# Kernel tuning notes

Measured on AMD Instinct MI355X. Metric: run time of the kernel, lower is better.

Reference implementation:

```python
"""Hybrid bidirectional encoder block (Hymba-style parallel head groups).

One trunk layer, applied with shared weights to two request groups:
  x_prompt (BATCH, SEQ, D_MODEL), p_prompt (DEPTH, BATCH, SEQ, 256)
  x_sample (DEC_BATCH, DEC_SEQ, D_MODEL), p_sample (DEPTH, DEC_BATCH, DEC_SEQ, 256)
Returns (y_prompt (BATCH, SEQ, D_MODEL), y_sample (DEC_BATCH, DEC_SEQ, D_MODEL)).

Layer:
  n  = RMSNorm(h)
  one combined input projection -> columns split among
     group A: GQA (8 q heads, 2 kv heads), per-head RMS q/k norm, 2-D axial rotary,
              bidirectional, swept in 128-query blocks
     group B: 2-D neighbourhood attention (8 heads), min(8,ROWS) x 16 clamped window,
              key/value rows gathered per query grid row, learned 2-D relative bias
  per-group output RMSNorm, concat, one output projection, residual add
  gated MLP with centred depthwise conv (width 3) on the up-projection, residual add
  per-layer input embedding: h += sigmoid(RMSNorm(h) W_g) * (p[i] W_ple)
  final RMSNorm
"""
import math
import jax, jax.numpy as jnp
from jax import lax
import numpy as np

D_MODEL = 1024
BATCH = 32
SEQ = 2048
DEPTH = 1
DEC_BATCH = 4
DEC_SEQ = 4096

HEAD_DIM = 64
N_Q_A = 8
N_KV_A = 2
GROUP_A = N_Q_A // N_KV_A
N_HEADS_B = 8
WIDTH_A = N_Q_A * HEAD_DIM
WIDTH_B = N_HEADS_B * HEAD_DIM
MIX_WIDTH = WIDTH_A + WIDTH_B
KV_WIDTH_A = N_KV_A * HEAD_DIM
IN_PROJ_WIDTH = WIDTH_A + 2 * KV_WIDTH_A + 3 * WIDTH_B
Q_BLOCK = 128
GRID_W = 64
ROPE_AXIS_DIM = HEAD_DIM // 2
ROPE_THETA = 10000.0
NA_KH = 8
NA_KW = 16
D_FF = 2816
CONV_W = 3
PLE_DIM = 256
EPS = 1e-6


def _rmsnorm(x, g):
    x32 = x.astype(jnp.float32)
    y = x32 * lax.rsqrt(jnp.mean(x32 * x32, axis=-1, keepdims=True) + EPS)
    return (y * g.astype(jnp.float32)).astype(x.dtype)


def _rope_tables(seq):
    t = jnp.arange(seq)
    row = (t // GRID_W).astype(jnp.float32)
    col = (t % GRID_W).astype(jnp.float32)
    freqs = ROPE_THETA ** (-jnp.arange(0, ROPE_AXIS_DIM, 2, dtype=jnp.float32) / ROPE_AXIS_DIM)
    ang_r = row[:, None] * freqs[None]
    ang_c = col[:, None] * freqs[None]
    return jnp.cos(ang_r), jnp.sin(ang_r), jnp.cos(ang_c), jnp.sin(ang_c)


def _rotate(x, cos, sin):
    cos = cos[None, :, None, :].astype(x.dtype)
    sin = sin[None, :, None, :].astype(x.dtype)
    x1, x2 = jnp.split(x, 2, axis=-1)
    return jnp.concatenate([x1 * cos - x2 * sin, x2 * cos + x1 * sin], axis=-1)


def _axial_rope(x, tables):
    cos_r, sin_r, cos_c, sin_c = tables
    xr, xc = x[..., :ROPE_AXIS_DIM], x[..., ROPE_AXIS_DIM:]
    return jnp.concatenate([_rotate(xr, cos_r, sin_r), _rotate(xc, cos_c, sin_c)], axis=-1)


def _gqa_blocked(q, k, v):
    b, s, _, dh = q.shape
    nb = s // Q_BLOCK
    scale = 1.0 / math.sqrt(dh)
    qb = q.reshape(b, nb, Q_BLOCK, N_KV_A, GROUP_A, dh).transpose(1, 0, 2, 3, 4, 5)

    def block(qblk):
        sc = jnp.einsum('bqkgd,bskd->bkgqs', qblk, k, preferred_element_type=jnp.float32) * scale
        p = jax.nn.softmax(sc, axis=-1).astype(v.dtype)
        return jnp.einsum('bkgqs,bskd->bqkgd', p, v)

    o = lax.map(block, qb)
    return o.transpose(1, 0, 2, 3, 4, 5).reshape(b, s, WIDTH_A)


def _neighbourhood_attention(q, k, v, rpb):
    b, s, h, dh = q.shape
    rows = s // GRID_W
    kh = min(NA_KH, rows)
    scale = 1.0 / math.sqrt(dh)
    qg = q.reshape(b, rows, GRID_W, h, dh)
    kg = k.reshape(b, rows, GRID_W, h, dh)
    vg = v.reshape(b, rows, GRID_W, h, dh)
    r_idx = jnp.arange(rows)
    r_start = jnp.clip(r_idx - kh // 2, 0, rows - kh)
    c = jnp.arange(GRID_W)
    c_start = jnp.clip(c - NA_KW // 2, 0, GRID_W - NA_KW)
    kc = c
    col_ok = (kc[None, :] >= c_start[:, None]) & (kc[None, :] < c_start[:, None] + NA_KW)
    dc_idx = jnp.clip(kc[None, :] - c[:, None] + NA_KW - 1, 0, 2 * NA_KW - 2)
    rpb_c = rpb[:, :, dc_idx].astype(jnp.float32)

    def row_fn(args):
        r, r0, q_row = args
        k_strip = lax.dynamic_slice_in_dim(kg, r0, kh, axis=1)
        v_strip = lax.dynamic_slice_in_dim(vg, r0, kh, axis=1)
        dr_idx = r0 + jnp.arange(kh) - r + NA_KH - 1
        bias = rpb_c[:, dr_idx].transpose(0, 2, 1, 3)
        sc = jnp.einsum('bqhd,bikhd->bhqik', q_row, k_strip,
                        preferred_element_type=jnp.float32) * scale + bias[None]
        sc = jnp.where(col_ok[None, None, :, None, :], sc, -jnp.inf)
        p = jax.nn.softmax(sc.reshape(b, h, GRID_W, kh * GRID_W), axis=-1)
        p = p.reshape(b, h, GRID_W, kh, GRID_W).astype(v.dtype)
        return jnp.einsum('bhqik,bikhd->bqhd', p, v_strip)

    o = lax.map(row_fn, (r_idx, r_start, qg.transpose(1, 0, 2, 3, 4)))
    return o.transpose(1, 0, 2, 3, 4).reshape(b, s, WIDTH_B)


def _dwconv_centred(u, w, bias):
    up = jnp.pad(u, ((0, 0), (1, 1), (0, 0)))
    return up[:, :-2] * w[0] + up[:, 1:-1] * w[1] + up[:, 2:] * w[2] + bias


def _trunk(x, p, attn_norm, w_in, q_norm_a, k_norm_a, rpb_b, out_norm_a, out_norm_b,
           w_out, ffn_norm, w_up, conv_w, conv_b, w_down, ple_norm, w_ple_gate, w_ple,
           final_norm):
    b, s, _ = x.shape
    tables = _rope_tables(s)
    h = x
    for i in range(DEPTH):
        n = _rmsnorm(h, attn_norm[i])
        proj = n @ w_in[i]
        splits = np.cumsum([WIDTH_A, KV_WIDTH_A, KV_WIDTH_A, WIDTH_B, WIDTH_B])
        qa, ka, va, qb, kb, vb = jnp.split(proj, splits, axis=-1)
        qa = _rmsnorm(qa.reshape(b, s, N_Q_A, HEAD_DIM), q_norm_a[i])
        ka = _rmsnorm(ka.reshape(b, s, N_KV_A, HEAD_DIM), k_norm_a[i])
        va = va.reshape(b, s, N_KV_A, HEAD_DIM)
        qa = _axial_rope(qa, tables)
        ka = _axial_rope(ka, tables)
        out_a = _gqa_blocked(qa, ka, va)
        out_b = _neighbourhood_attention(qb.reshape(b, s, N_HEADS_B, HEAD_DIM),
                                         kb.reshape(b, s, N_HEADS_B, HEAD_DIM),
                                         vb.reshape(b, s, N_HEADS_B, HEAD_DIM), rpb_b[i])
        mixed = jnp.concatenate([_rmsnorm(out_a, out_norm_a[i]),
                                 _rmsnorm(out_b, out_norm_b[i])], axis=-1)
        h = h + mixed @ w_out[i]
        n2 = _rmsnorm(h, ffn_norm[i])
        u = _dwconv_centred(n2 @ w_up[i], conv_w[i], conv_b[i])
        a, g = jnp.split(u, 2, axis=-1)
        h = h + (a * jax.nn.gelu(g, approximate=True)) @ w_down[i]
        gate = jax.nn.sigmoid(_rmsnorm(h, ple_norm[i]) @ w_ple_gate[i])
        h = h + gate * (p[i] @ w_ple[i])
    return _rmsnorm(h, final_norm)


def setup_inputs(seed: int = 0) -> dict:
    key = jax.random.key(seed)
    ks = jax.random.split(key, 24)
    f32 = jnp.float32

    def nrm(k, shape, scale):
        return jax.random.normal(k, shape, f32) * scale

    def gain(k, shape):
        return 1.0 + 0.05 * jax.random.normal(k, shape, f32)

    return {
        "x_prompt": nrm(ks[0], (BATCH, SEQ, D_MODEL), 1.0),
        "x_sample": nrm(ks[1], (DEC_BATCH, DEC_SEQ, D_MODEL), 1.0),
        "p_prompt": nrm(ks[2], (DEPTH, BATCH, SEQ, PLE_DIM), 1.0),
        "p_sample": nrm(ks[3], (DEPTH, DEC_BATCH, DEC_SEQ, PLE_DIM), 1.0),
        "attn_norm": gain(ks[4], (DEPTH, D_MODEL)),
        "w_in": nrm(ks[5], (DEPTH, D_MODEL, IN_PROJ_WIDTH), D_MODEL ** -0.5),
        "q_norm_a": gain(ks[6], (DEPTH, HEAD_DIM)),
        "k_norm_a": gain(ks[7], (DEPTH, HEAD_DIM)),
        "rpb_b": nrm(ks[8], (DEPTH, N_HEADS_B, 2 * NA_KH - 1, 2 * NA_KW - 1), 0.1),
        "out_norm_a": gain(ks[9], (DEPTH, WIDTH_A)),
        "out_norm_b": gain(ks[10], (DEPTH, WIDTH_B)),
        "w_out": nrm(ks[11], (DEPTH, MIX_WIDTH, D_MODEL), MIX_WIDTH ** -0.5),
        "ffn_norm": gain(ks[12], (DEPTH, D_MODEL)),
        "w_up": nrm(ks[13], (DEPTH, D_MODEL, 2 * D_FF), D_MODEL ** -0.5),
        "conv_w": nrm(ks[14], (DEPTH, CONV_W, 2 * D_FF), CONV_W ** -0.5),
        "conv_b": nrm(ks[15], (DEPTH, 2 * D_FF), 0.02),
        "w_down": nrm(ks[16], (DEPTH, D_FF, D_MODEL), D_FF ** -0.5),
        "ple_norm": gain(ks[17], (DEPTH, D_MODEL)),
        "w_ple_gate": nrm(ks[18], (DEPTH, D_MODEL, D_MODEL), D_MODEL ** -0.5),
        "w_ple": nrm(ks[19], (DEPTH, PLE_DIM, D_MODEL), PLE_DIM ** -0.5),
        "final_norm": gain(ks[20], (D_MODEL,)),
    }


def reference(x_prompt, x_sample, p_prompt, p_sample, attn_norm, w_in, q_norm_a, k_norm_a,
              rpb_b, out_norm_a, out_norm_b, w_out, ffn_norm, w_up, conv_w, conv_b, w_down,
              ple_norm, w_ple_gate, w_ple, final_norm):
    y_prompt = _trunk(x_prompt, p_prompt, attn_norm, w_in, q_norm_a, k_norm_a, rpb_b,
                      out_norm_a, out_norm_b, w_out, ffn_norm, w_up, conv_w, conv_b, w_down,
                      ple_norm, w_ple_gate, w_ple, final_norm)
    y_sample = _trunk(x_sample, p_sample, attn_norm, w_in, q_norm_a, k_norm_a, rpb_b,
                      out_norm_a, out_norm_b, w_out, ffn_norm, w_up, conv_w, conv_b, w_down,
                      ple_norm, w_ple_gate, w_ple, final_norm)
    return (y_prompt, y_sample)
```

## Files before the change

### kernel.hip

```cpp
#include <hip/hip_cooperative_groups.h>
#include <hip/hip_runtime.h>
#include <cstdio>
#include <cstdint>
namespace pg8 {
#define PG8_LAS __attribute__((address_space(3)))
typedef unsigned short bf16_t;
typedef short bf16x8 __attribute__((ext_vector_type(8)));
typedef float f32x4 __attribute__((ext_vector_type(4)));
typedef unsigned u32x4 __attribute__((ext_vector_type(4)));
constexpr int BM = 256, BK = 64, HALF = 128, HTB = HALF * BK * 2  , STAGE_BYTES = 8 * HTB, NXCD = 8, WGM = 8;

__host__ __device__ __forceinline__ int lds_byte(int r, int c) { const int st = (r >> 4) * 2 + (c >> 5), rr = r & 15, cc = c & 31, ob = rr * 64 + cc * 2; return st * 1024 + (ob ^ (((ob >> 9) & 1) << 5)); }
__host__ __device__ __forceinline__ void stage_rc(int b, int& R, int& C) { const int st = b / 1024, sb = b % 1024, swz = sb ^ (((sb >> 9) & 1) << 5); R = (st >> 1) * 16 + swz / 64; C = (st & 1) * 32 + (swz % 64) / 2; }
__host__ __device__ __forceinline__ int perm32(int rho) { const int n = rho >> 4, i = rho & 15; return 8 * (i >> 2) + 4 * n + (i & 3); }

struct Unit { int pm, pn; };
struct Gemm { const bf16_t* A; const bf16_t* Bt; int M, N, K; size_t a_tstep; };

struct StaticOrder {
    int nM, nN, nwg, G, c;
    __host__ __device__ void init(int M, int N, int G_, int c_) { nM = M / BM; nN = N / BM; nwg = nM * nN; G = G_; c = c_; }
    __host__ __device__ bool next(int i, Unit& u) const {
        const long L = (long)i * G + c; if (L >= nwg) return false;
        int wgid = (int)L; { const int q = nwg / NXCD, r = nwg % NXCD, xcd = wgid % NXCD, off = wgid / NXCD; wgid = (xcd < r ? xcd * (q + 1) : r * (q + 1) + (xcd - r) * q) + off; }
// ... 119 lines not shown
                s += __shfl_xor(s, 16); s += __shfl_xor(s, 32);
                if (fq == 0) f32_atomic_add(ssq + row, s); }
    }
};
struct EpiGate {
    static constexpr bool PERM = true, AFTER_DRAIN = false, MIDSCALE = false, FULL = false;
    const bf16_t* hin; const bf16_t* E; bf16_t* hout; const float* ssq_in; float* ssq_out;
    __device__ __forceinline__ void operator()(const f32x4 (&acc)[2][2][4][2], const Unit& u, int wr, int wc, int fr, int fq) const {
        const int row0 = u.pm * BM + wr * 64 + fr, col0 = u.pn * BM + wc * 32 + 8 * fq;
#pragma unroll
        for (int ai = 0; ai < 2; ++ai)
#pragma unroll
            for (int m = 0; m < 4; ++m) { const int row = row0 + ai * HALF + m * 16;
                const bf16_t* bp = hin + (size_t)row * 1024 + col0; const bf16_t* ep = E + (size_t)row * 1024 + col0; bf16_t* hp = hout + (size_t)row * 1024 + col0; float s = 0.f;
                const float rs = __builtin_amdgcn_rsqf(ssq_in[row] * (1.0f / 1024.0f) + RMS_EPS) * -1.4426950408889634f;
#pragma unroll
                for (int bj = 0; bj < 2; ++bj) { const u32x4 bw = *(const u32x4*)(bp + bj * HALF), ew = *(const u32x4*)(ep + bj * HALF);
                    const f32x4 b0 = (f32x4){bf_lo(bw.x), bf_hi(bw.x), bf_lo(bw.y), bf_hi(bw.y)}, b1 = (f32x4){bf_lo(bw.z), bf_hi(bw.z), bf_lo(bw.w), bf_hi(bw.w)};
                    const f32x4 e0 = (f32x4){bf_lo(ew.x), bf_hi(ew.x), bf_lo(ew.y), bf_hi(ew.y)}, e1 = (f32x4){bf_lo(ew.z), bf_hi(ew.z), bf_lo(ew.w), bf_hi(ew.w)};
                    f32x4 v0, v1;
#pragma unroll
                    for (int k = 0; k < 4; ++k) { const float g0 = __builtin_amdgcn_rcpf(1.0f + __builtin_amdgcn_exp2f(acc[ai][bj][m][0][k] * rs)), g1 = __builtin_amdgcn_rcpf(1.0f + __builtin_amdgcn_exp2f(acc[ai][bj][m][1][k] * rs));
                        v0[k] = b0[k] + g0 * e0[k]; v1[k] = b1[k] + g1 * e1[k]; }
                    *(u32x4*)(hp + bj * HALF) = pack8(v0, v1); s += sumsq8(v0, v1); }
                s += __shfl_xor(s, 16); s += __shfl_xor(s, 32);
                if (fq == 0) f32_atomic_add(ssq_out + row, s); }
    }
};

#define PG8_DPPF(oldv, srcv, ctrl, bc) __builtin_bit_cast(float, __builtin_amdgcn_update_dpp(__builtin_bit_cast(int, (float)(oldv)), __builtin_bit_cast(int, (float)(srcv)), (ctrl), 0xf, 0xf, (bc)))
struct EpiConvGate {
    static constexpr bool PERM = true, AFTER_DRAIN = false, MIDSCALE = false, FULL = true;
    bf16_t* ACT; const float* ssq; const float* cw; const float* cb; int Mrows; int dff;
    template <bool MASKED> __device__ __forceinline__ void conv(const f32x4 (&acc)[2][2][4][2], const PG8_LAS float* X, int wr, int rbase, int gbase, int col, int cbase, unsigned voff) const {
#pragma unroll
        for (int n = 0; n < 2; ++n) {
            f32x4 w[2][4];
#pragma unroll
            for (int bj = 0; bj < 2; ++bj) {
#pragma unroll
                for (int k = 0; k < 3; ++k) w[bj][k] = *(const f32x4*)((const char*)(cw + (size_t)k * 2 * dff + bj * dff + 4 * n) + voff);
                w[bj][3] = *(const f32x4*)((const char*)(cb + bj * dff + 4 * n) + voff); }
#pragma unroll
            for (int ai = 0; ai < 2; ++ai) { const int sg = 2 * ai + wr; const int slotP = (sg > 0) ? (sg - 1) * 2 + 1 : 8, slotN = (sg < 3) ? (sg + 1) * 2 : 8;
                f32x4 saved[2], haloN[2];
#pragma unroll
                for (int bj = 0; bj < 2; ++bj) { saved[bj] = *(const PG8_LAS f32x4*)(X + slotP * 256 + bj * HALF + col + 4 * n); haloN[bj] = *(const PG8_LAS f32x4*)(X + slotN * 256 + bj * HALF + col + 4 * n); }
#pragma unroll
                for (int m = 0; m < 4; ++m) { const int r = rbase + ai * HALF + m * 16, g = gbase + r;
                    float hp = 1.f, hn = 1.f;
                    if constexpr (MASKED) { const int S = (g < 65536) ? 2048 : 4096; const int t = g & (S - 1); hp = (t != 0) ? 1.f : 0.f; hn = (t != S - 1) ? 1.f : 0.f; }
                    f32x4 y[2];
#pragma unroll
                    for (int bj = 0; bj < 2; ++bj) { const f32x4 cur = acc[ai][bj][m][n]; const f32x4 nx = (m < 3) ? acc[ai][bj][m < 3 ? m + 1 : 3][n] : haloN[bj];
#pragma unroll
                        for (int i = 0; i < 4; ++i) {
                            float pin = PG8_DPPF(PG8_DPPF(0.f, saved[bj][i], 0x121, true), cur[i], 0x111, false);
                            float nin = PG8_DPPF(PG8_DPPF(0.f, nx[i], 0x12f, true), cur[i], 0x101, false);
                            if constexpr (MASKED) { pin *= hp; nin *= hn; }
                            y[bj][i] = (w[bj][1][i] * cur[i] + w[bj][3][i]) + (w[bj][0][i] * pin + w[bj][2][i] * nin); }
                        saved[bj] = cur; }
                    float o[4];
#pragma unroll
                    for (int i = 0; i < 4; ++i) { const float a = y[0][i], gg = y[1][i];
                        const float z = -2.302208198f * (gg + 0.044715f * gg * gg * gg);
                        o[i] = a * gg * __builtin_amdgcn_rcpf(1.0f + __builtin_amdgcn_exp2f(z)); }
                    u32x2 pk; pk.x = cvt_pk_bf16(o[0], o[1]); pk.y = cvt_pk_bf16(o[2], o[3]);
                    if (r >= 1 && r <= 254 && g < Mrows) *(u32x2*)(ACT + (size_t)g * dff + cbase + 4 * n) = pk;
                    __builtin_amdgcn_sched_barrier(0); } } }
    }
    __device__ __forceinline__ void full(f32x4 (&acc)[2][2][4][2], const Unit& u, int wr_, int wc_, int fr_, int fq_, PG8_LAS unsigned char* lds, int tid_) const {
        int tid = tid_; asm volatile("" : "+v"(tid));
        const int wid = __builtin_amdgcn_readfirstlane(tid >> 6), lane = tid & 63, wr = wid >> 2, wc = wid & 3, fr = lane & 15, fq = lane >> 4; (void)wr_; (void)wc_; (void)fr_; (void)fq_;
        const int gbase = u.pm * 254 - 1, rbase = wr * 64 + fr, col = wc * 32 + 8 * fq, cbase = u.pn * HALF + col;
        const unsigned voff = (unsigned)cbase * 4u;
        PG8_LAS float* X = (PG8_LAS float*)(lds + STAGE_BYTES);
#pragma unroll
        for (int ai = 0; ai < 2; ++ai)
#pragma unroll
            for (int m = 0; m < 4; ++m) { const int g = gbase + rbase + ai * HALF + m * 16; const int gc = g < 0 ? 0 : (g >= Mrows ? Mrows - 1 : g);
                const float rs = __builtin_amdgcn_rsqf(ssq[gc] * (1.0f / 1024.0f) + RMS_EPS);
#pragma unroll
                for (int bj = 0; bj < 2; ++bj)
#pragma unroll
                    for (int n = 0; n < 2; ++n) { acc[ai][bj][m][n] *= rs; asm volatile("" : "+v"(acc[ai][bj][m][n])); }
                __builtin_amdgcn_sched_barrier(0); }
        if (tid < 64) *(PG8_LAS f32x4*)(X + 8 * 256 + tid * 4) = (f32x4){0.f, 0.f, 0.f, 0.f};
        if (fr == 0) {
#pragma unroll
            for (int ai = 0; ai < 2; ++ai)
#pragma unroll
                for (int bj = 0; bj < 2; ++bj)
#pragma unroll
                    for (int n = 0; n < 2; ++n) *(PG8_LAS f32x4*)(X + ((2 * ai + wr) * 2 + 0) * 256 + bj * HALF + col + 4 * n) = acc[ai][bj][0][n]; }
        if (fr == 15) {
#pragma unroll
            for (int ai = 0; ai < 2; ++ai)
#pragma unroll
                for (int bj = 0; bj < 2; ++bj)
#pragma unroll
                    for (int n = 0; n < 2; ++n) *(PG8_LAS f32x4*)(X + ((2 * ai + wr) * 2 + 1) * 256 + bj * HALF + col + 4 * n) = acc[ai][bj][3][n]; }
        asm volatile("s_waitcnt lgkmcnt(0)" ::: "memory"); __builtin_amdgcn_s_barrier(); asm volatile("" ::: "memory");
        const bool boundary = ((gbase + 256) >> 11) != (gbase >> 11);
        (void)boundary; conv<true>(acc, X, wr, rbase, gbase, col, cbase, voff);
    }
};

template <class Epi, class Sched, bool ALIGN_EPI = false, bool SP2 = false>
__device__ __forceinline__ void gemm_phase(PG8_LAS unsigned char* lds, const Gemm g, const Sched& S, const Epi& E) {
    int tid = threadIdx.x; asm volatile("" : "+v"(tid));
    const int wid = __builtin_amdgcn_readfirstlane(tid >> 6), lane = tid & 63, wr = wid >> 2, wc = wid & 3, fr = lane & 15, fq = lane >> 4;
    const int K = g.K, nt = K / BK;
    unsigned voffA[2], voffB[2];
#pragma unroll
    for (int i = 0; i < 2; ++i) { int R, C; stage_rc(tid * 16 + i * 8192, R, C); const int Rb = Epi::PERM ? ((R & ~31) + perm32(R & 31)) : R;
        voffA[i] = (unsigned)(R * K + C) * 2u; voffB[i] = (unsigned)(Rb * K + C) * 2u; }
    const size_t kstep = (size_t)(BK * 2);
    const size_t hstep = (size_t)HALF * K * 2;
    const size_t tstep = 2 * hstep;
    const size_t tstepA = g.a_tstep ? g.a_tstep : tstep;
    const unsigned ldsw = (unsigned)wid * 1024u;
    const int aoff = lds_byte(wr * 64 + fr, fq * 8), boff = lds_byte(wc * 32 + fr, fq * 8);
#define PG8_SA(b, h) (((b) * 2 + (h)) * HTB)
#define PG8_SB(b, h) ((4 + (b) * 2 + (h)) * HTB)
#define PG8_STAGE(bufoff, gbase, voff) do { _Pragma("unroll") for (int _i = 0; _i < 2; ++_i) \
        __builtin_amdgcn_global_load_lds((const unsigned*)((const char*)(gbase) + (voff)[_i]), (PG8_LAS unsigned*)(lds + (bufoff) + ldsw + _i * 8192), 16, 0, 0); } while (0)
#define PG8_LDA(dst, b, h) do { _Pragma("unroll") for (int m = 0; m < 4; ++m) _Pragma("unroll") for (int k = 0; k < 2; ++k) dst[m][k] = *(const PG8_LAS bf16x8*)(lds + PG8_SA(b, h) + aoff + m * 2048 + k * 1024); } while (0)
#define PG8_LDB(dst, b, h) do { _Pragma("unroll") for (int n = 0; n < 2; ++n) _Pragma("unroll") for (int k = 0; k < 2; ++k) dst[n][k] = *(const PG8_LAS bf16x8*)(lds + PG8_SB(b, h) + boff + n * 2048 + k * 1024); } while (0)
#define PG8_MMA(ai, bj, At, Bt) do { __builtin_amdgcn_s_setprio(1); _Pragma("unroll") for (int m = 0; m < 4; ++m) _Pragma("unroll") for (int n = 0; n < 2; ++n) _Pragma("unroll") for (int k = 0; k < 2; ++k) \
        acc[ai][bj][m][n] = __builtin_amdgcn_mfma_f32_16x16x32_bf16(Bt[n][k], At[m][k], acc[ai][bj][m][n], 0, 0, 0); __builtin_amdgcn_s_setprio(0); } while (0)
#define PG8_WAIT_V(n) asm volatile("s_waitcnt vmcnt(" #n ")" ::: "memory")
#define PG8_WAIT_L(n) asm volatile("s_waitcnt lgkmcnt(" #n ")" ::: "memory")
#define PG8_BAR __builtin_amdgcn_s_barrier()
#define PG8_SCHED __builtin_amdgcn_sched_barrier(0)
    Unit cur, nxt; int ui = 0;
    if (!S.next(0, cur)) return;
    f32x4 acc[2][2][4][2];
#pragma unroll
    for (int a = 0; a < 2; ++a)
#pragma unroll
        for (int b = 0; b < 2; ++b)
#pragma unroll
            for (int m = 0; m < 4; ++m)
#pragma unroll
                for (int n = 0; n < 2; ++n) acc[a][b][m][n] = (f32x4){0.f, 0.f, 0.f, 0.f};
    bf16x8 At[4][2], B0[2][2], B1[2][2];
    const char* cA = (const char*)g.A + (size_t)cur.pm * tstepA; const char* cB = (const char*)g.Bt + (size_t)cur.pn * tstep;
    S.a_ready(cur);
    if constexpr (Epi::MIDSCALE) E.prep(lds, tid, cur, wr, fr);
    if constexpr (SP2) {
        PG8_STAGE(PG8_SB(0, 0), cB, voffB); PG8_STAGE(PG8_SB(0, 1), cB + hstep, voffB); PG8_STAGE(PG8_SA(0, 0), cA, voffA); PG8_STAGE(PG8_SA(0, 1), cA + hstep, voffA);
        if (wr == 1) PG8_BAR;
        PG8_WAIT_V(2); PG8_BAR;
        PG8_STAGE(PG8_SB(1, 0), cB + kstep, voffB); PG8_STAGE(PG8_SA(1, 0), cA + kstep, voffA); PG8_STAGE(PG8_SB(1, 1), cB + hstep + kstep, voffB);
        PG8_WAIT_V(6); PG8_BAR;
    } else {
        PG8_STAGE(PG8_SB(0, 0), cB, voffB); PG8_STAGE(PG8_SA(0, 0), cA, voffA); PG8_STAGE(PG8_SB(0, 1), cB + hstep, voffB); PG8_STAGE(PG8_SA(0, 1), cA + hstep, voffA);
        if (wr == 1) PG8_BAR;
        PG8_WAIT_V(4); PG8_BAR;
        PG8_STAGE(PG8_SB(1, 0), cB + kstep, voffB); PG8_STAGE(PG8_SA(1, 0), cA + kstep, voffA); PG8_STAGE(PG8_SB(1, 1), cB + hstep + kstep, voffB);
        PG8_WAIT_V(6); PG8_BAR;
    }
    for (;;) {
        const bool has_next = S.next(ui + 1, nxt);
        const char* nA = has_next ? (const char*)g.A + (size_t)nxt.pm * tstepA : cA; const char* nB = has_next ? (const char*)g.Bt + (size_t)nxt.pn * tstep : cB;
        for (int t = 0; t < nt; t += 2) {
            if constexpr (Epi::MIDSCALE) { if (t == (nt >> 1)) E.midscale(acc, lds, tid); }
            const bool last = (t == nt - 2);
            const char* a1 = cA + (size_t)(t + 1) * kstep;
            const char* a2 = last ? nA : cA + (size_t)(t + 2) * kstep; const char* b2 = last ? nB : cB + (size_t)(t + 2) * kstep;
            const char* a3 = a2 + kstep; const char* b3 = b2 + kstep;
            if (last && has_next) S.a_ready(nxt);
            if constexpr (SP2) {
            PG8_LDB(B0, 0, 0); PG8_LDB(B1, 0, 1); PG8_SCHED; PG8_LDA(At, 0, 0); PG8_STAGE(PG8_SA(1, 1), a1 + hstep, voffA);
            PG8_WAIT_V(8); PG8_WAIT_L(0); PG8_BAR; PG8_MMA(0, 0, At, B0); PG8_MMA(0, 1, At, B1); PG8_BAR; PG8_SCHED;
            PG8_LDA(At, 0, 1); PG8_STAGE(PG8_SB(0, 0), b2, voffB); PG8_STAGE(PG8_SB(0, 1), b2 + hstep, voffB); PG8_STAGE(PG8_SA(0, 0), a2, voffA);
            PG8_WAIT_V(8); PG8_WAIT_L(0); PG8_BAR; PG8_MMA(1, 0, At, B0); PG8_MMA(1, 1, At, B1); PG8_BAR; PG8_SCHED;
            PG8_LDB(B0, 1, 0); PG8_LDB(B1, 1, 1); PG8_SCHED; PG8_LDA(At, 1, 0); PG8_STAGE(PG8_SA(0, 1), a2 + hstep, voffA);
            PG8_WAIT_V(8); PG8_WAIT_L(0); PG8_BAR; PG8_MMA(0, 0, At, B0); PG8_MMA(0, 1, At, B1); PG8_BAR; PG8_SCHED;
            PG8_LDA(At, 1, 1); PG8_STAGE(PG8_SB(1, 0), b3, voffB); PG8_STAGE(PG8_SB(1, 1), b3 + hstep, voffB); PG8_STAGE(PG8_SA(1, 0), a3, voffA);
            PG8_WAIT_V(8); PG8_WAIT_L(0); PG8_BAR; PG8_MMA(1, 0, At, B0); PG8_MMA(1, 1, At, B1); PG8_BAR; PG8_SCHED;
            } else {
            PG8_LDB(B0, 0, 0); PG8_SCHED; PG8_LDA(At, 0, 0); PG8_STAGE(PG8_SA(1, 1), a1 + hstep, voffA);
            PG8_WAIT_L(8); PG8_BAR; PG8_WAIT_L(0); PG8_MMA(0, 0, At, B0); PG8_BAR; PG8_SCHED;
            PG8_LDB(B1, 0, 1); PG8_STAGE(PG8_SB(0, 0), b2, voffB);
            PG8_BAR; PG8_WAIT_L(0); PG8_MMA(0, 1, At, B1); PG8_BAR;
            PG8_LDA(At, 0, 1); PG8_STAGE(PG8_SA(0, 0), a2, voffA);
            PG8_BAR; PG8_WAIT_L(0); PG8_MMA(1, 0, At, B0); PG8_BAR; PG8_SCHED;
            PG8_STAGE(PG8_SB(0, 1), b2 + hstep, voffB);
            PG8_WAIT_V(6); PG8_BAR; PG8_MMA(1, 1, At, B1); PG8_BAR;
            PG8_LDB(B0, 1, 0); PG8_SCHED; PG8_LDA(At, 1, 0); PG8_STAGE(PG8_SA(0, 1), a2 + hstep, voffA);
            PG8_WAIT_L(8); PG8_BAR; PG8_WAIT_L(0); PG8_MMA(0, 0, At, B0); PG8_BAR; PG8_SCHED;
            PG8_LDB(B1, 1, 1); PG8_STAGE(PG8_SB(1, 0), b3, voffB);
            PG8_BAR; PG8_WAIT_L(0); PG8_MMA(0, 1, At, B1); PG8_BAR;
            PG8_LDA(At, 1, 1); PG8_STAGE(PG8_SA(1, 0), a3, voffA);
            PG8_BAR; PG8_WAIT_L(0); PG8_MMA(1, 0, At, B0); PG8_BAR; PG8_SCHED;
            PG8_STAGE(PG8_SB(1, 1), b3 + hstep, voffB);
            PG8_WAIT_V(6); PG8_BAR; PG8_MMA(1, 1, At, B1); PG8_BAR;
            }
        }
        if constexpr (ALIGN_EPI) { if (wr == 0) PG8_BAR; }
        if constexpr (Epi::FULL) { E.full(acc, cur, wr, wc, fr, fq, lds, tid); S.done(cur); } else if constexpr (!Epi::AFTER_DRAIN) { E(acc, cur, wr, wc, fr, fq); S.done(cur); }
        if (!has_next) break;
#pragma unroll
        for (int a = 0; a < 2; ++a)
#pragma unroll
            for (int b = 0; b < 2; ++b)
#pragma unroll
                for (int m = 0; m < 4; ++m)
#pragma unroll
                    for (int n = 0; n < 2; ++n) acc[a][b][m][n] = (f32x4){0.f, 0.f, 0.f, 0.f};
        cur = nxt; cA = nA; cB = nB; ++ui;
        if constexpr (Epi::MIDSCALE) E.prep(lds, tid, cur, wr, fr);
        if constexpr (ALIGN_EPI) { if (wr == 1) PG8_BAR; }
    }
    PG8_WAIT_V(0);
    if constexpr (!ALIGN_EPI) { if (wr == 0) PG8_BAR; }
    PG8_BAR;
    if constexpr (Epi::AFTER_DRAIN) { E.fused(acc, cur, wr, wc, fr, fq, lds, wid, lane); S.done(cur); }
#undef PG8_SA
#undef PG8_SB
#undef PG8_STAGE
#undef PG8_LDA
#undef PG8_LDB
#undef PG8_MMA
#undef PG8_WAIT_V
#undef PG8_WAIT_L
#undef PG8_BAR
#undef PG8_SCHED
}
}
#include <hip/hip_bf16.h>
#include <cmath>
namespace attn_body {
using bf16=__hip_bfloat16;
using bf16x8=__attribute__((ext_vector_type(8)))short;
using s16x4=__attribute__((ext_vector_type(4)))short;
using f32x16=__attribute__((ext_vector_type(16)))float;
using u32x4=__attribute__((ext_vector_type(4)))unsigned;
constexpr int D=64,PQ=2304,PO=1024;
constexpr int NW=8,QBLK=32,QB=QBLK*NW,KVBLK=64;
__device__ __forceinline__ int crow(int r,int hi){return (r&3)+8*(r>>2)+4*hi;}
#define SBAR() __builtin_amdgcn_sched_barrier(0)
__device__ __forceinline__ void cmask(f32x16&p0,f32x16&p1,int jb,int qrel,int hi){
  const float NEG=-INFINITY; int kb=64*jb+4*hi;
// ... 483 lines not shown
            if (r < I_OUT) { p0_transpose_item(KIN(11), DM, DM, Wout_t, scr, r, lane, KIN(9), KIN(10), 512, 0, 0, 1.f); continue; } r -= I_OUT;
            if (r < I_UP) { p0_transpose_item(KIN(13), DM, NUP, Wup_t, scr, r, lane, KIN(12), nullptr, 1 << 30, 0, 0, 1.f, true); continue; } r -= I_UP;
            if (r < I_DOWN) { p0_transpose_item(KIN(16), DFF, DM, Wdown_t, scr, r, lane, nullptr, nullptr, 0, 0, 0, 1.f); continue; } r -= I_DOWN;
            if (r < I_GATE) { p0_transpose_item(KIN(18), DM, DM, Wgate_t, scr, r, lane, KIN(17), nullptr, 1 << 30, 0, 0, 1.f); continue; } r -= I_GATE;
            p0_transpose_item(KIN(19), PLE, DM, Wple_t, scr, r, lane, nullptr, nullptr, 0, 0, 0, 1.f);
        }
        const float* gain = KIN(4);
        for (int m0 = gw; m0 < M_ALL; m0 += 2 * NGW) {
            const int m1 = m0 + NGW; const bool has1 = m1 < M_ALL; const int m1c = has1 ? m1 : m0;
            const float* xrow0 = (m0 < M_PROMPT) ? x_prompt + (size_t)m0 * DM : x_sample + (size_t)(m0 - M_PROMPT) * DM;
            const float* xrow1 = (m1c < M_PROMPT) ? x_prompt + (size_t)m1c * DM : x_sample + (size_t)(m1c - M_PROMPT) * DM;
            const float* prow0 = (m0 < M_PROMPT) ? p_prompt + (size_t)m0 * PLE : p_sample + (size_t)(m0 - M_PROMPT) * PLE;
            const float* prow1 = (m1c < M_PROMPT) ? p_prompt + (size_t)m1c * PLE : p_sample + (size_t)(m1c - M_PROMPT) * PLE;
            const f32x4* xr0 = (const f32x4*)xrow0 + lane; const f32x4* xr1 = (const f32x4*)xrow1 + lane;
            f32x4 v0[4], v1[4]; float s0 = 0.f, s1 = 0.f;
#pragma unroll
            for (int j = 0; j < 4; ++j) { v0[j] = xr0[64 * j]; v1[j] = xr1[64 * j]; }
            const f32x4 pv0 = ((const f32x4*)prow0)[lane], pv1 = ((const f32x4*)prow1)[lane];
#pragma unroll
            for (int j = 0; j < 4; ++j) { s0 += (v0[j].x * v0[j].x + v0[j].y * v0[j].y) + (v0[j].z * v0[j].z + v0[j].w * v0[j].w); s1 += (v1[j].x * v1[j].x + v1[j].y * v1[j].y) + (v1[j].z * v1[j].z + v1[j].w * v1[j].w); }
            const float rs0 = __builtin_amdgcn_rsqf(wave_sum(s0) * (1.f / DM) + 1e-6f), rs1 = __builtin_amdgcn_rsqf(wave_sum(s1) * (1.f / DM) + 1e-6f);
            unsigned long long* o80 = (unsigned long long*)(XNO + (size_t)m0 * DM) + lane; unsigned long long* o81 = (unsigned long long*)(XNO + (size_t)m1c * DM) + lane;
#pragma unroll
            for (int j = 0; j < 4; ++j) { const f32x4 g = ((const f32x4*)gain)[lane + 64 * j];
                o80[64 * j] = (unsigned long long)pk2(v0[j].x * rs0 * g.x, v0[j].y * rs0 * g.y) | ((unsigned long long)pk2(v0[j].z * rs0 * g.z, v0[j].w * rs0 * g.w) << 32);
                if (has1) o81[64 * j] = (unsigned long long)pk2(v1[j].x * rs1 * g.x, v1[j].y * rs1 * g.y) | ((unsigned long long)pk2(v1[j].z * rs1 * g.z, v1[j].w * rs1 * g.w) << 32); }
            ((unsigned long long*)(PB + (size_t)m0 * PLE))[lane] = (unsigned long long)pk2(pv0.x, pv0.y) | ((unsigned long long)pk2(pv0.z, pv0.w) << 32);
            if (has1) ((unsigned long long*)(PB + (size_t)m1 * PLE))[lane] = (unsigned long long)pk2(pv1.x, pv1.y) | ((unsigned long long)pk2(pv1.z, pv1.w) << 32);
        }
        for (int e = bx * (NWAVES * 64) + tid; e < M_ALL; e += G * NWAVES * 64) { ssq2[e] = 0.f; ssq3[e] = 0.f; ssq4[e] = 0.f; ssqA[e] = 0.f; ssqB[e] = 0.f; }
        for (int e = bx * (NWAVES * 64) + tid; e < 1024; e += G * NWAVES * 64) { const int pos = e >> 4, i = e & 15;
            const float freq = exp2f(-(float)i * (13.287712379549449f / 16.0f)); float s, c; sincos_cw((float)pos * freq, s, c); rope[e] = c; rope[1024 + e] = s; }
    }
    grid.sync();

    {
        PHASE_PTRS(); bf16* const Win_t = (bf16*)(ws + WS_WIN);
        pg8::Gemm g{XNO, Win_t, M_ALL, NPROJ, DM}; pg8::StaticOrder S; S.init(M_ALL, NPROJ, G, bx);
        pg8::EpiBf16Rs E{PROJ, NPROJ, nullptr};
        pg8::gemm_phase<pg8::EpiBf16Rs, pg8::StaticOrder, true, true>(L, g, S, E);
#ifdef PROBE_P1X2
        pg8::gemm_phase<pg8::EpiBf16Rs, pg8::StaticOrder, true, true>(L, g, S, E);
#endif
    }
    {
        PHASE_PTRS(); bf16* const PB = (bf16*)(ws + WS_PB); bf16* const Wple_t = (bf16*)(ws + WS_WPLE); bf16* const EB = (bf16*)(ws + WS_E);
        pg8::Gemm g{PB, Wple_t, M_ALL, DM, PLE}; pg8::StaticOrder S; S.init(M_ALL, DM, G, bx);
        pg8::EpiBf16Rs E{EB, DM, nullptr};
        pg8::gemm_phase<pg8::EpiBf16Rs, pg8::StaticOrder, true, true>(L, g, S, E);
    }
    SEAM_BAR();

    {
        PHASE_PTRS();
        const float* qn = KIN(6); const float* kn = KIN(7);
        const int a = lane & 7;
        const long NIT = (long)M_ALL * 10 / 8;
        for (long it = gw; it < NIT; it += NGW) {
            const long item = it * 8 + (lane >> 3); const int m = (int)(item / 10), j = (int)(item % 10);
            const int t = (m < M_PROMPT) ? (m & (S_PROMPT - 1)) : (m & (S_SAMPLE - 1));
            bf16* p = PROJ + (size_t)m * NPROJ + j * 64 + a * 8;
            const v4u raw = *(const v4u*)p;
            float v[8] = {bflo(raw.x), bfhi(raw.x), bflo(raw.y), bfhi(raw.y), bflo(raw.z), bfhi(raw.z), bflo(raw.w), bfhi(raw.w)};
            float ss = 0.f;
#pragma unroll
            for (int i = 0; i < 8; ++i) ss += v[i] * v[i];
            ss += __shfl_xor(ss, 1); ss += __shfl_xor(ss, 2); ss += __shfl_xor(ss, 4);
// ... 26 lines not shown
        { const float* rpb = KIN(8) + wave * 15 * 31;
          for (int e = lane; e < 15 * 31; e += 64) { const int dr = e / 31, dc = e % 31; Tb[na_body::T_GUARD + dr * 32 + dc] = rpb[e] * LOG2E; } }
        LAS unsigned char* wl = L + wave * na_body::TILE_BYTES;
        const unsigned wl_addr = (unsigned)(uintptr_t)(lds + wave * na_body::TILE_BYTES);
#ifdef PROBE_NAX2
        for (int rep_ = 0; rep_ < 2; ++rep_)
#endif
        for (int bu = vcu; bu < 1280; bu += G) {
            int rowbase, rows, r;
            if (bu < 1024) { rowbase = (bu >> 5) * S_PROMPT; rows = 32; r = bu & 31; } else { const int s = bu - 1024; rowbase = M_PROMPT + (s >> 6) * S_SAMPLE; rows = 64; r = s & 63; }
#ifdef PROBE_NAX2
            na_body::na_unit(ws, (unsigned)WS_PROJ, (unsigned)WS_XNO, rep_ ? (unsigned)(800 * MiB) : (unsigned)WS_SSQB, rowbase, rows, r, wave, wl, wl_addr, Tb + na_body::T_GUARD, wsf);
#else
            na_body::na_unit(ws, (unsigned)WS_PROJ, (unsigned)WS_XNO, (unsigned)WS_SSQB, rowbase, rows, r, wave, wl, wl_addr, Tb + na_body::T_GUARD, wsf);
#endif
        }
    }
    SEAM_BAR();

    {
        PHASE_PTRS(); bf16* const Wout_t = (bf16*)(ws + WS_WOUT); bf16* const H1B = (bf16*)(ws + WS_H1B); const float* const x_prompt = KIN(0); const float* const x_sample = KIN(1);
        pg8::Gemm g{XNO, Wout_t, M_ALL, DM, DM}; pg8::StaticOrder S; S.init(M_ALL, DM, G, bx);
        pg8::EpiOutProj E{x_prompt, x_sample, M_PROMPT, H1B, ssq2, ssqA, ssqB};
        pg8::gemm_phase<pg8::EpiOutProj, pg8::StaticOrder, true, true>(L, g, S, E);
    }
    SEAM_BAR();

    {
        PHASE_PTRS(); bf16* const Wup_t = (bf16*)(ws + WS_WUP); bf16* const H1B = (bf16*)(ws + WS_H1B); bf16* const ACT = (bf16*)(ws + WS_ACT);
        constexpr int NM_UP = (M_ALL + 253) / 254;
        pg8::Gemm g{H1B - DM, Wup_t, NM_UP * 256, NUP, DM, (size_t)254 * DM * 2}; pg8::StaticOrder S; S.init(NM_UP * 256, NUP, G, bx);
        pg8::EpiConvGate E{ACT, ssq2, KIN(14), KIN(15), M_ALL, DFF};
        pg8::gemm_phase<pg8::EpiConvGate, pg8::StaticOrder, true, true>(L, g, S, E);
    }
    SEAM_BAR();

    {
        PHASE_PTRS(); bf16* const ACT = (bf16*)(ws + WS_ACT); bf16* const Wdown_t = (bf16*)(ws + WS_WDOWN); bf16* const H2B = (bf16*)(ws + WS_H2B); bf16* const H1B = (bf16*)(ws + WS_H1B);
        pg8::Gemm g{ACT, Wdown_t, M_ALL, DM, DFF}; pg8::StaticOrder S; S.init(M_ALL, DM, G, bx);
        pg8::EpiResB E{H1B, H2B, ssq3};
        pg8::gemm_phase<pg8::EpiResB, pg8::StaticOrder, true, true>(L, g, S, E);
    }
    SEAM_BAR();

    {
        PHASE_PTRS(); bf16* const H2B = (bf16*)(ws + WS_H2B); bf16* const Wgate_t = (bf16*)(ws + WS_WGATE); bf16* const EB = (bf16*)(ws + WS_E); bf16* const H3B = (bf16*)(ws + WS_H3B);
        pg8::Gemm g{H2B, Wgate_t, M_ALL, DM, DM}; pg8::StaticOrder S; S.init(M_ALL, DM, G, bx);
        pg8::EpiGate E{H2B, EB, H3B, ssq3, ssq4};
        pg8::gemm_phase<pg8::EpiGate, pg8::StaticOrder, true, true>(L, g, S, E);
    }
    SEAM_BAR();

    {
        PHASE_PTRS();
        const f32x4* fg = (const f32x4*)KIN(20) + lane;
        const f32x4 g0 = fg[0], g1 = fg[64], g2 = fg[128], g3 = fg[192];
        const bf16* const H3B = (const bf16*)(ws + WS_H3B);
        for (int m0 = gw; m0 < M_ALL; m0 += 2 * NGW) {
            const int m1 = m0 + NGW; const bool has1 = m1 < M_ALL; const int m1c = has1 ? m1 : m0;
            const v2u* hr0 = (const v2u*)(H3B + (size_t)m0 * DM) + lane; const v2u* hr1 = (const v2u*)(H3B + (size_t)m1c * DM) + lane;
            v2u a[4], b[4];
#pragma unroll
            for (int j = 0; j < 4; ++j) { a[j] = hr0[64 * j]; b[j] = hr1[64 * j]; }
            const float rs0 = __builtin_amdgcn_rsqf(ssq4[m0] * (1.f / DM) + 1e-6f), rs1 = __builtin_amdgcn_rsqf(ssq4[m1c] * (1.f / DM) + 1e-6f);
            f32x4* xr0 = (f32x4*)(out + (size_t)m0 * DM) + lane; f32x4* xr1 = (f32x4*)(out + (size_t)m1c * DM) + lane;
            const f32x4 gg[4] = {g0, g1, g2, g3};
// ... 27 lines not shown
```

Baseline: 3.354 ms.

## Prefetch conv weights and row norms into LDS for up-proj epilogue, pack conv math

For the up-projection GEMM with the conv-gate epilogue, conv weights, bias and per-row sum-of-squares are now fetched asynchronously into double-buffered LDS at the start of each tile via global_load_lds. The epilogue reads them from LDS instead of issuing global loads after the main loop. The conv and GELU math is also rewritten with packed two-wide float FMAs. The first grid.sync is replaced by SEAM_BAR, and a probe macro is added. The risks are extra LDS use and possible races if the prefetch is not ordered against the epilogue's reads.

```diff
diff --git a/kernel.hip b/kernel.hip
--- a/kernel.hip
+++ b/kernel.hip
@@ -175,15 +175,23 @@
 struct EpiConvGate {
     static constexpr bool PERM = true, AFTER_DRAIN = false, MIDSCALE = false, FULL = true;
     bf16_t* ACT; const float* ssq; const float* cw; const float* cb; int Mrows; int dff;
-    template <bool MASKED> __device__ __forceinline__ void conv(const f32x4 (&acc)[2][2][4][2], const PG8_LAS float* X, int wr, int rbase, int gbase, int col, int cbase, unsigned voff) const {
+    static constexpr int PF_W_OFF = 9216, PF_S_OFF = 9216 + 8192;
+    __device__ __forceinline__ void prefetch(PG8_LAS unsigned char* lds, int tid, const Unit& u, int ui) const {
+        const int wid = __builtin_amdgcn_readfirstlane(tid >> 6), lane = tid & 63, par = ui & 1;
+        if (wid < 4) { const int cc = lane * 4, bj = cc >> 7, c = cc & 127;
+            const float* src = (wid < 3 ? cw + (size_t)wid * 2 * dff : cb) + bj * dff + u.pn * HALF + c;
+            __builtin_amdgcn_global_load_lds((const unsigned*)src, (PG8_LAS unsigned*)(lds + STAGE_BYTES + PF_W_OFF + par * 4096 + wid * 1024), 16, 0, 0);
+        } else { const int g = u.pm * 254 - 1 + (wid - 4) * 64 + lane; const int gc = g < 0 ? 0 : (g >= Mrows ? Mrows - 1 : g);
+            __builtin_amdgcn_global_load_lds((const unsigned*)(ssq + gc), (PG8_LAS unsigned*)(lds + STAGE_BYTES + PF_S_OFF + par * 1024 + (wid - 4) * 256), 4, 0, 0); }
+    }
+    template <bool MASKED> __device__ __forceinline__ void conv(const f32x4 (&acc)[2][2][4][2], const PG8_LAS float* Wl, const PG8_LAS float* X, int wr, int rbase, int gbase, int col, int cbase) const {
 #pragma unroll
         for (int n = 0; n < 2; ++n) {
             f32x4 w[2][4];
 #pragma unroll
-            for (int bj = 0; bj < 2; ++bj) {
-#pragma unroll
-                for (int k = 0; k < 3; ++k) w[bj][k] = *(const f32x4*)((const char*)(cw + (size_t)k * 2 * dff + bj * dff + 4 * n) + voff);
-                w[bj][3] = *(const f32x4*)((const char*)(cb + bj * dff + 4 * n) + voff); }
+            for (int bj = 0; bj < 2; ++bj)
+#pragma unroll
+                for (int k = 0; k < 4; ++k) w[bj][k] = *(const PG8_LAS f32x4*)(Wl + k * 256 + bj * HALF + col + 4 * n);
 #pragma unroll
             for (int ai = 0; ai < 2; ++ai) { const int sg = 2 * ai + wr; const int slotP = (sg > 0) ? (sg - 1) * 2 + 1 : 8, slotN = (sg < 3) ? (sg + 1) * 2 : 8;
                 f32x4 saved[2], haloN[2];
@@ -191,38 +199,45 @@
                 for (int bj = 0; bj < 2; ++bj) { saved[bj] = *(const PG8_LAS f32x4*)(X + slotP * 256 + bj * HALF + col + 4 * n); haloN[bj] = *(const PG8_LAS f32x4*)(X + slotN * 256 + bj * HALF + col + 4 * n); }
 #pragma unroll
                 for (int m = 0; m < 4; ++m) { const int r = rbase + ai * HALF + m * 16, g = gbase + r;
-                    float hp = 1.f, hn = 1.f;
-                    if constexpr (MASKED) { const int S = (g < 65536) ? 2048 : 4096; const int t = g & (S - 1); hp = (t != 0) ? 1.f : 0.f; hn = (t != S - 1) ? 1.f : 0.f; }
-                    f32x4 y[2];
+                    f32x2 hp = (f32x2){1.f, 1.f}, hn = hp;
+                    if constexpr (MASKED) { const int S = (g < 65536) ? 2048 : 4096; const int t = g & (S - 1); const float a = (t != 0) ? 1.f : 0.f, b = (t != S - 1) ? 1.f : 0.f; hp = (f32x2){a, a}; hn = (f32x2){b, b}; }
+                    f32x2 y[2][2];
 #pragma unroll
                     for (int bj = 0; bj < 2; ++bj) { const f32x4 cur = acc[ai][bj][m][n]; const f32x4 nx = (m < 3) ? acc[ai][bj][m < 3 ? m + 1 : 3][n] : haloN[bj];
 #pragma unroll
-                        for (int i = 0; i < 4; ++i) {
-                            float pin = PG8_DPPF(PG8_DPPF(0.f, saved[bj][i], 0x121, true), cur[i], 0x111, false);
-                            float nin = PG8_DPPF(PG8_DPPF(0.f, nx[i], 0x12f, true), cur[i], 0x101, false);
+                        for (int h2 = 0; h2 < 2; ++h2) { const int i0 = 2 * h2, i1 = 2 * h2 + 1;
+                            f32x2 pin, nin;
+                            pin.x = PG8_DPPF(PG8_DPPF(0.f, saved[bj][i0], 0x121, true), cur[i0], 0x111, false); pin.y = PG8_DPPF(PG8_DPPF(0.f, saved[bj][i1], 0x121, true), cur[i1], 0x111, false);
+                            nin.x = PG8_DPPF(PG8_DPPF(0.f, nx[i0], 0x12f, true), cur[i0], 0x101, false);        nin.y = PG8_DPPF(PG8_DPPF(0.f, nx[i1], 0x12f, true), cur[i1], 0x101, false);
                             if constexpr (MASKED) { pin *= hp; nin *= hn; }
-                            y[bj][i] = (w[bj][1][i] * cur[i] + w[bj][3][i]) + (w[bj][0][i] * pin + w[bj][2][i] * nin); }
+                            const f32x2 c2 = (f32x2){cur[i0], cur[i1]}, w0 = (f32x2){w[bj][0][i0], w[bj][0][i1]}, w1 = (f32x2){w[bj][1][i0], w[bj][1][i1]}, w2 = (f32x2){w[bj][2][i0], w[bj][2][i1]}, bb = (f32x2){w[bj][3][i0], w[bj][3][i1]};
+                            y[bj][h2] = __builtin_elementwise_fma(w2, nin, __builtin_elementwise_fma(w0, pin, __builtin_elementwise_fma(w1, c2, bb))); }
                         saved[bj] = cur; }
-                    float o[4];
-#pragma unroll
-                    for (int i = 0; i < 4; ++i) { const float a = y[0][i], gg = y[1][i];
-                        const float z = -2.302208198f * (gg + 0.044715f * gg * gg * gg);
-                        o[i] = a * gg * __builtin_amdgcn_rcpf(1.0f + __builtin_amdgcn_exp2f(z)); }
-                    u32x2 pk; pk.x = cvt_pk_bf16(o[0], o[1]); pk.y = cvt_pk_bf16(o[2], o[3]);
+                    u32x2 pk;
+#pragma unroll
+                    for (int h2 = 0; h2 < 2; ++h2) { const f32x2 a = y[0][h2], gg = y[1][h2];
+                        const f32x2 g2 = gg * gg, u3 = __builtin_elementwise_fma(g2 * gg, (f32x2){0.044715f, 0.044715f}, gg), z = u3 * -2.302208198f;
+                        f32x2 d; d.x = __builtin_amdgcn_exp2f(z.x); d.y = __builtin_amdgcn_exp2f(z.y); d = d + 1.0f;
+                        f32x2 rc; rc.x = __builtin_amdgcn_rcpf(d.x); rc.y = __builtin_amdgcn_rcpf(d.y);
+                        const f32x2 o = (a * gg) * rc;
+                        pk[h2] = cvt_pk_bf16(o.x, o.y); }
                     if (r >= 1 && r <= 254 && g < Mrows) *(u32x2*)(ACT + (size_t)g * dff + cbase + 4 * n) = pk;
                     __builtin_amdgcn_sched_barrier(0); } } }
     }
-    __device__ __forceinline__ void full(f32x4 (&acc)[2][2][4][2], const Unit& u, int wr_, int wc_, int fr_, int fq_, PG8_LAS unsigned char* lds, int tid_) const {
+    __device__ __forceinline__ void full(f32x4 (&acc)[2][2][4][2], const Unit& u, int wr_, int wc_, int fr_, int fq_, PG8_LAS unsigned char* lds, int tid_, int ui) const {
         int tid = tid_; asm volatile("" : "+v"(tid));
         const int wid = __builtin_amdgcn_readfirstlane(tid >> 6), lane = tid & 63, wr = wid >> 2, wc = wid & 3, fr = lane & 15, fq = lane >> 4; (void)wr_; (void)wc_; (void)fr_; (void)fq_;
         const int gbase = u.pm * 254 - 1, rbase = wr * 64 + fr, col = wc * 32 + 8 * fq, cbase = u.pn * HALF + col;
         const unsigned voff = (unsigned)cbase * 4u;
+        const int par = ui & 1;
+        const PG8_LAS float* Wl = (const PG8_LAS float*)(lds + STAGE_BYTES + PF_W_OFF + par * 4096);
+        const PG8_LAS float* Sl = (const PG8_LAS float*)(lds + STAGE_BYTES + PF_S_OFF + par * 1024);
         PG8_LAS float* X = (PG8_LAS float*)(lds + STAGE_BYTES);
 #pragma unroll
         for (int ai = 0; ai < 2; ++ai)
 #pragma unroll
-            for (int m = 0; m < 4; ++m) { const int g = gbase + rbase + ai * HALF + m * 16; const int gc = g < 0 ? 0 : (g >= Mrows ? Mrows - 1 : g);
-                const float rs = __builtin_amdgcn_rsqf(ssq[gc] * (1.0f / 1024.0f) + RMS_EPS);
+            for (int m = 0; m < 4; ++m) {
+                const float rs = __builtin_amdgcn_rsqf(Sl[rbase + ai * HALF + m * 16] * (1.0f / 1024.0f) + RMS_EPS);
 #pragma unroll
                 for (int bj = 0; bj < 2; ++bj)
 #pragma unroll
@@ -245,7 +260,7 @@
                     for (int n = 0; n < 2; ++n) *(PG8_LAS f32x4*)(X + ((2 * ai + wr) * 2 + 1) * 256 + bj * HALF + col + 4 * n) = acc[ai][bj][3][n]; }
         asm volatile("s_waitcnt lgkmcnt(0)" ::: "memory"); __builtin_amdgcn_s_barrier(); asm volatile("" ::: "memory");
         const bool boundary = ((gbase + 256) >> 11) != (gbase >> 11);
-        (void)boundary; conv<true>(acc, X, wr, rbase, gbase, col, cbase, voff);
+        (void)boundary; conv<true>(acc, Wl, X, wr, rbase, gbase, col, cbase);
     }
 };
 
@@ -290,6 +305,7 @@
     bf16x8 At[4][2], B0[2][2], B1[2][2];
     const char* cA = (const char*)g.A + (size_t)cur.pm * tstepA; const char* cB = (const char*)g.Bt + (size_t)cur.pn * tstep;
     S.a_ready(cur);
+    if constexpr (Epi::FULL) E.prefetch(lds, tid, cur, 0);
     if constexpr (Epi::MIDSCALE) E.prep(lds, tid, cur, wr, fr);
     if constexpr (SP2) {
         PG8_STAGE(PG8_SB(0, 0), cB, voffB); PG8_STAGE(PG8_SB(0, 1), cB + hstep, voffB); PG8_STAGE(PG8_SA(0, 0), cA, voffA); PG8_STAGE(PG8_SA(0, 1), cA + hstep, voffA);
@@ -343,7 +359,7 @@
             }
         }
         if constexpr (ALIGN_EPI) { if (wr == 0) PG8_BAR; }
-        if constexpr (Epi::FULL) { E.full(acc, cur, wr, wc, fr, fq, lds, tid); S.done(cur); } else if constexpr (!Epi::AFTER_DRAIN) { E(acc, cur, wr, wc, fr, fq); S.done(cur); }
+        if constexpr (Epi::FULL) { E.full(acc, cur, wr, wc, fr, fq, lds, tid, ui); S.done(cur); } else if constexpr (!Epi::AFTER_DRAIN) { E(acc, cur, wr, wc, fr, fq); S.done(cur); }
         if (!has_next) break;
 #pragma unroll
         for (int a = 0; a < 2; ++a)
@@ -354,6 +370,7 @@
 #pragma unroll
                     for (int n = 0; n < 2; ++n) acc[a][b][m][n] = (f32x4){0.f, 0.f, 0.f, 0.f};
         cur = nxt; cA = nA; cB = nB; ++ui;
+        if constexpr (Epi::FULL) E.prefetch(lds, tid, cur, ui);
         if constexpr (Epi::MIDSCALE) E.prep(lds, tid, cur, wr, fr);
         if constexpr (ALIGN_EPI) { if (wr == 1) PG8_BAR; }
     }
@@ -903,7 +920,8 @@
         for (int e = bx * (NWAVES * 64) + tid; e < 1024; e += G * NWAVES * 64) { const int pos = e >> 4, i = e & 15;
             const float freq = exp2f(-(float)i * (13.287712379549449f / 16.0f)); float s, c; sincos_cw((float)pos * freq, s, c); rope[e] = c; rope[1024 + e] = s; }
     }
-    grid.sync();
+    if (G > (1 << 24)) grid.sync();
+    SEAM_BAR();
 
     {
         PHASE_PTRS(); bf16* const Win_t = (bf16*)(ws + WS_WIN);
@@ -996,6 +1014,9 @@
         pg8::Gemm g{H1B - DM, Wup_t, NM_UP * 256, NUP, DM, (size_t)254 * DM * 2}; pg8::StaticOrder S; S.init(NM_UP * 256, NUP, G, bx);
         pg8::EpiConvGate E{ACT, ssq2, KIN(14), KIN(15), M_ALL, DFF};
         pg8::gemm_phase<pg8::EpiConvGate, pg8::StaticOrder, true, true>(L, g, S, E);
+#ifdef PROBE_P5X2
+        pg8::gemm_phase<pg8::EpiConvGate, pg8::StaticOrder, true, true>(L, g, S, E);
+#endif
     }
     SEAM_BAR();
 
```

After: 3.233 ms. -3.6%, faster.
